# Performance work log

Hardware: AMD Instinct MI355X
Metric: run time of the kernel (lower is better)

## Reference

```python
"""Hybrid bidirectional encoder trunk (DEPTH layers) applied to two request batches with shared weights.

Inputs:
  x_prompt (BATCH, SEQ, D_MODEL), x_sample (DEC_BATCH, DEC_SEQ, D_MODEL), plus per-layer stacked weights.
Outputs:
  (y_prompt (BATCH, SEQ, D_MODEL), y_sample (DEC_BATCH, DEC_SEQ, D_MODEL)).

Per layer (sandwich RMSNorm around every sub-layer):
  x += 0.5 * post(SwiGLU_1(pre(x)))                      # macaron half-step FFN
  x += post(Mix(pre(x)))                                 # parallel gated token mixers
  x += 0.5 * post(SwiGLU_2(pre(x)))                      # macaron half-step FFN
Mix(u): one combined input projection -> [A: GQA + qk-RMSNorm + 2-D axial rotary,
  B: 2-D neighbourhood attention with relative-position bias, C: bidirectional chunked GLA,
  per-branch sigmoid gates]; each branch projected to D_MODEL, gated sum, one output projection.
"""
import jax, jax.numpy as jnp
from jax import lax
import numpy as np

D_MODEL = 2048
BATCH = 16
SEQ = 2048
DEPTH = 4
DEC_BATCH = 8
DEC_SEQ = 2048

GRID_W = 64
HEAD_DIM = 128
A_Q = D_MODEL // 2
A_HEADS = A_Q // HEAD_DIM
A_KV_HEADS = A_HEADS // 4
A_GROUP = A_HEADS // A_KV_HEADS
A_KV = A_KV_HEADS * HEAD_DIM
ROPE_THETA = 10000.0
Q_BLOCK = 128
B_W = D_MODEL // 4
B_HEADS = B_W // HEAD_DIM
NA_ROWS = 8
NA_COLS = 16
C_V = D_MODEL // 4
C_HEADS = 4
C_DV = C_V // C_HEADS
C_DK = C_DV // 2
C_K = C_HEADS * C_DK
C_RANK = 16
C_TAU = 16.0
C_CHUNK = 64
D_FF = 5632
EPS = 1e-6
N_BRANCH = 3

SPLITS = (A_Q, A_KV, A_KV,
          B_W, B_W, B_W,
          C_K, C_K, C_V, C_V,
          C_RANK, C_RANK,
          D_MODEL, D_MODEL, D_MODEL)
N_IN = sum(SPLITS)
SPLIT_IDX = tuple(int(i) for i in np.cumsum(SPLITS)[:-1])


def rms_norm(x, gain):
    x32 = x.astype(jnp.float32)
    y = x32 * lax.rsqrt(jnp.mean(x32 * x32, axis=-1, keepdims=True) + EPS)
    return (y * gain.astype(jnp.float32)).astype(x.dtype)


def swiglu(x, w_in, w_out):
    g, u = jnp.split(x @ w_in, 2, axis=-1)
    return (jax.nn.silu(g) * u) @ w_out


def axial_rope(n_tok):
    t = jnp.arange(n_tok)
    pos_r = (t // GRID_W).astype(jnp.float32)
    pos_c = (t % GRID_W).astype(jnp.float32)
    half = HEAD_DIM // 2
    inv = ROPE_THETA ** (-jnp.arange(0, half, 2, dtype=jnp.float32) / half)
    ang = jnp.concatenate([pos_r[:, None] * inv, pos_c[:, None] * inv], axis=-1)
    return jnp.cos(ang), jnp.sin(ang)


def apply_rope(x, cos, sin):
    xp = x.astype(jnp.float32).reshape(*x.shape[:-1], HEAD_DIM // 2, 2)
    x1, x2 = xp[..., 0], xp[..., 1]
    c = cos[None, :, None, :]
    s = sin[None, :, None, :]
    out = jnp.stack([x1 * c - x2 * s, x1 * s + x2 * c], axis=-1)
    return out.reshape(x.shape).astype(x.dtype)


def mixer_a(q, k, v, qk_gain, cos, sin):
    bsz, n_tok, _ = q.shape
    q = q.reshape(bsz, n_tok, A_HEADS, HEAD_DIM)
    k = k.reshape(bsz, n_tok, A_KV_HEADS, HEAD_DIM)
    v = v.reshape(bsz, n_tok, A_KV_HEADS, HEAD_DIM)
    q = apply_rope(rms_norm(q, qk_gain[0]), cos, sin)
    k = apply_rope(rms_norm(k, qk_gain[1]), cos, sin)
    n_blk = n_tok // Q_BLOCK
    qb_all = q.reshape(bsz, n_blk, Q_BLOCK, A_KV_HEADS, A_GROUP, HEAD_DIM).transpose(1, 0, 2, 3, 4, 5)
    scale = HEAD_DIM ** -0.5

    def block(qb):
        s = jnp.einsum('bqkgd,bskd->bkgqs', qb, k, preferred_element_type=jnp.float32) * scale
        p = jax.nn.softmax(s, axis=-1).astype(v.dtype)
        return jnp.einsum('bkgqs,bskd->bqkgd', p, v)

    o = lax.map(block, qb_all)
    return o.transpose(1, 0, 2, 3, 4, 5).reshape(bsz, n_tok, A_Q)


def mixer_b(q, k, v, rpb):
    bsz, n_tok, _ = q.shape
    rows = n_tok // GRID_W
    wr = min(NA_ROWS, rows)
    q = q.reshape(bsz, rows, GRID_W, B_HEADS, HEAD_DIM) * (HEAD_DIM ** -0.5)
    k = k.reshape(bsz, rows, GRID_W, B_HEADS, HEAD_DIM)
    v = v.reshape(bsz, rows, GRID_W, B_HEADS, HEAD_DIM)
    cols = jnp.arange(GRID_W)
    col_start = jnp.clip(cols - NA_COLS // 2, 0, GRID_W - NA_COLS)
    col_idx = col_start[:, None] + jnp.arange(NA_COLS)[None, :]
    dc = col_idx - cols[:, None] + (NA_COLS - 1)

    def row_block(r):
        rs = jnp.clip(r - wr // 2, 0, rows - wr)
        kb = lax.dynamic_slice_in_dim(k, rs, wr, axis=1)
        vb = lax.dynamic_slice_in_dim(v, rs, wr, axis=1)
        kw = kb[:, :, col_idx]
        vw = vb[:, :, col_idx]
        dr = rs + jnp.arange(wr) - r + (NA_ROWS - 1)
        bias = rpb[:, dr[:, None, None], dc[None, :, :]]
        qr = lax.dynamic_index_in_dim(q, r, axis=1, keepdims=False)
        s = jnp.einsum('bqhd,bwqjhd->bhqwj', qr, kw, preferred_element_type=jnp.float32)
        s = s + bias.transpose(0, 2, 1, 3)[None].astype(jnp.float32)
        p = jax.nn.softmax(s.reshape(bsz, B_HEADS, GRID_W, wr * NA_COLS), axis=-1)
        p = p.reshape(bsz, B_HEADS, GRID_W, wr, NA_COLS).astype(v.dtype)
        return jnp.einsum('bhqwj,bwqjhd->bqhd', p, vw)

    o = lax.map(row_block, jnp.arange(rows))
    return o.transpose(1, 0, 2, 3, 4).reshape(bsz, n_tok, B_W)


def gla_scan(q, k, v, g):
    bsz, n_tok, n_h, dk = q.shape
    dv = v.shape[-1]
    n_ch = n_tok // C_CHUNK

    def to_chunks(t):
        return t.reshape(bsz, n_ch, C_CHUNK, n_h, t.shape[-1]).transpose(1, 0, 3, 2, 4)

    mask = jnp.tril(jnp.ones((C_CHUNK, C_CHUNK), dtype=bool))

    def step(state, inp):
        qi, ki, vi, gi = inp
        b = jnp.cumsum(gi, axis=-2)
        diff = b[:, :, :, None, :] - b[:, :, None, :, :]
        decay = jnp.exp(jnp.where(mask[:, :, None], diff, -jnp.inf))
        attn = jnp.einsum('bhid,bhjd,bhijd->bhij', qi, ki, decay)
        o = jnp.einsum('bhij,bhjv->bhiv', attn, vi) + jnp.einsum('bhid,bhdv->bhiv', qi * jnp.exp(b), state)
        b_last = b[:, :, -1:, :]
        state = jnp.exp(b_last[:, :, 0, :, None]) * state + jnp.einsum('bhjd,bhjv->bhdv', ki * jnp.exp(b_last - b), vi)
        return state, o

    state0 = jnp.zeros((bsz, n_h, dk, dv), jnp.float32)
    _, o = lax.scan(step, state0, (to_chunks(q), to_chunks(k), to_chunks(v), to_chunks(g)))
    return o.transpose(1, 0, 3, 2, 4).reshape(bsz, n_tok, n_h, dv)


def mixer_c(xq, xk, xv, xog, lr_f, lr_b, w_decay, b_decay, onorm):
    bsz, n_tok, _ = xq.shape
    f32 = jnp.float32
    q = xq.astype(f32).reshape(bsz, n_tok, C_HEADS, C_DK) * (C_DK ** -0.5)
    k = xk.astype(f32).reshape(bsz, n_tok, C_HEADS, C_DK)
    v = xv.astype(f32).reshape(bsz, n_tok, C_HEADS, C_DV)

    def log_decay(lr, w2, b2):
        z = lr.astype(f32) @ w2.astype(f32) + b2.astype(f32)
        return (jax.nn.log_sigmoid(z) / C_TAU).reshape(bsz, n_tok, C_HEADS, C_DK)

    g_f = log_decay(lr_f, w_decay[0], b_decay[0])
    g_b = log_decay(lr_b, w_decay[1], b_decay[1])
    flip = lambda t: jnp.flip(t, axis=1)
    o_f = gla_scan(q, k, v, g_f)
    o_b = flip(gla_scan(flip(q), flip(k), flip(v), flip(g_b)))
    o = rms_norm(o_f + o_b, onorm).reshape(bsz, n_tok, C_V)
    o = o * jax.nn.silu(xog.astype(f32))
    return o.astype(xq.dtype)


def token_mixing(u, w_in, gate_bias, qk_norm_a, rpb_b, w_decay_c, b_decay_c, onorm_c,
                 w_br_a, w_br_b, w_br_c, w_out, cos, sin):
    proj = u @ w_in
    (aq, ak, av, bq, bk, bv, cq, ck, cv, cog, clf, clb, ga, gb, gc) = jnp.split(proj, SPLIT_IDX, axis=-1)
    ya = mixer_a(aq, ak, av, qk_norm_a, cos, sin) @ w_br_a
    yb = mixer_b(bq, bk, bv, rpb_b) @ w_br_b
    yc = mixer_c(cq, ck, cv, cog, clf, clb, w_decay_c, b_decay_c, onorm_c) @ w_br_c
    merged = (jax.nn.sigmoid(ga + gate_bias[0]) * ya
              + jax.nn.sigmoid(gb + gate_bias[1]) * yb
              + jax.nn.sigmoid(gc + gate_bias[2]) * yc)
    return merged @ w_out


def trunk(x, norm_gains, w_in, gate_bias, qk_norm_a, rpb_b, w_decay_c, b_decay_c, onorm_c,
          w_br_a, w_br_b, w_br_c, w_out, w_ffn1_in, w_ffn1_out, w_ffn2_in, w_ffn2_out):
    cos, sin = axial_rope(x.shape[1])
    for l in range(DEPTH):
        ng = norm_gains[l]
        x = x + 0.5 * rms_norm(swiglu(rms_norm(x, ng[0]), w_ffn1_in[l], w_ffn1_out[l]), ng[1])
        mix = token_mixing(rms_norm(x, ng[2]), w_in[l], gate_bias[l], qk_norm_a[l], rpb_b[l],
                           w_decay_c[l], b_decay_c[l], onorm_c[l], w_br_a[l], w_br_b[l], w_br_c[l],
                           w_out[l], cos, sin)
        x = x + rms_norm(mix, ng[3])
        x = x + 0.5 * rms_norm(swiglu(rms_norm(x, ng[4]), w_ffn2_in[l], w_ffn2_out[l]), ng[5])
    return x


def setup_inputs(seed: int = 0) -> dict:
    key = jax.random.key(seed)
    ks = jax.random.split(key, 20)
    f32 = jnp.float32

    def dense(k, shape, fan_in):
        return jax.random.normal(k, shape, f32) * (fan_in ** -0.5)

    return {
        "x_prompt": jax.random.normal(ks[0], (BATCH, SEQ, D_MODEL), f32),
        "x_sample": jax.random.normal(ks[1], (DEC_BATCH, DEC_SEQ, D_MODEL), f32),
        "norm_gains": 1.0 + 0.02 * jax.random.normal(ks[2], (DEPTH, 6, D_MODEL), f32),
        "w_in": dense(ks[3], (DEPTH, D_MODEL, N_IN), D_MODEL),
        "gate_bias": 0.02 * jax.random.normal(ks[4], (DEPTH, N_BRANCH, D_MODEL), f32),
        "qk_norm_a": 1.0 + 0.02 * jax.random.normal(ks[5], (DEPTH, 2, HEAD_DIM), f32),
        "rpb_b": 0.1 * jax.random.normal(ks[6], (DEPTH, B_HEADS, 2 * NA_ROWS - 1, 2 * NA_COLS - 1), f32),
        "w_decay_c": dense(ks[7], (DEPTH, 2, C_RANK, C_K), C_RANK),
        "b_decay_c": 0.1 * jax.random.normal(ks[8], (DEPTH, 2, C_K), f32),
        "onorm_c": 1.0 + 0.02 * jax.random.normal(ks[9], (DEPTH, C_DV), f32),
        "w_br_a": dense(ks[10], (DEPTH, A_Q, D_MODEL), A_Q),
        "w_br_b": dense(ks[11], (DEPTH, B_W, D_MODEL), B_W),
        "w_br_c": dense(ks[12], (DEPTH, C_V, D_MODEL), C_V),
        "w_out": dense(ks[13], (DEPTH, D_MODEL, D_MODEL), D_MODEL),
        "w_ffn1_in": dense(ks[14], (DEPTH, D_MODEL, 2 * D_FF), D_MODEL),
        "w_ffn1_out": dense(ks[15], (DEPTH, D_FF, D_MODEL), D_FF),
        "w_ffn2_in": dense(ks[16], (DEPTH, D_MODEL, 2 * D_FF), D_MODEL),
        "w_ffn2_out": dense(ks[17], (DEPTH, D_FF, D_MODEL), D_FF),
    }


def reference(x_prompt, x_sample, norm_gains, w_in, gate_bias, qk_norm_a, rpb_b, w_decay_c, b_decay_c,
              onorm_c, w_br_a, w_br_b, w_br_c, w_out, w_ffn1_in, w_ffn1_out, w_ffn2_in, w_ffn2_out):
    y_prompt = trunk(x_prompt, norm_gains, w_in, gate_bias, qk_norm_a, rpb_b, w_decay_c, b_decay_c, onorm_c,
                     w_br_a, w_br_b, w_br_c, w_out, w_ffn1_in, w_ffn1_out, w_ffn2_in, w_ffn2_out)
    y_sample = trunk(x_sample, norm_gains, w_in, gate_bias, qk_norm_a, rpb_b, w_decay_c, b_decay_c, onorm_c,
                     w_br_a, w_br_b, w_br_c, w_out, w_ffn1_in, w_ffn1_out, w_ffn2_in, w_ffn2_out)
    return (y_prompt, y_sample)
```

## Files before the change

kernel.hip:

```cpp
#include <hip/hip_runtime.h>
#include <cstdio>
#include <cstdint>

#ifndef ONE_LAUNCH
#define ONE_LAUNCH 1
#endif
#ifndef WGM_FI
#define WGM_FI 4
#endif
#ifndef WGM_FO
#define WGM_FO 2
#endif
#ifndef WGM_M1
#define WGM_M1 4
#endif
#ifndef WGM_M45
#define WGM_M45 4
#endif
#ifndef ATT_DUP
#define ATT_DUP 0
#endif
#ifndef DUP_MASK
#define DUP_MASK 0u
#endif
// ... 19 lines not shown
constexpr int NGATE = 6144;
constexpr int NIN = 10784, NIN_PAD = 11008;
constexpr int C_AQ = 0, C_AK = 1024, C_AV = 1280, C_BQ = 1536, C_BK = 2048, C_BV = 2560, C_CQ = 3072, C_CK = 3328, C_CV = 3584, C_OG = 4096;
constexpr int C_OC = 3072;
constexpr float EPS = 1e-6f;

constexpr size_t MiB = 1u << 20;
constexpr size_t WS_CTL = 0, CTL_BYTES = 1 * MiB;
constexpr size_t WS_WIN = 2 * MiB;
constexpr size_t WS_WF1I = 45 * MiB;
constexpr size_t WS_WF1O = 89 * MiB;
constexpr size_t WS_WF2I = 111 * MiB;
constexpr size_t WS_WF2O = 155 * MiB;
constexpr size_t WS_WBRA = 177 * MiB;
constexpr size_t WS_WBRB = 181 * MiB;
constexpr size_t WS_WBRC = 183 * MiB;
constexpr size_t WS_WOUT = 185 * MiB;
constexpr size_t WS_XN = 193 * MiB;
constexpr size_t WS_BIG = 385 * MiB;
constexpr size_t WS_PROJ = WS_BIG;
constexpr size_t WS_GATES = WS_BIG + 432 * MiB;
constexpr size_t WS_LR = WS_BIG + 1008 * MiB;
constexpr size_t WS_H = WS_BIG;
constexpr size_t WS_Y = WS_BIG + 528 * MiB;
constexpr size_t WS_OFB = WS_BIG + 1014 * MiB;
constexpr size_t WS_MG = WS_OFB + 48 * MiB;
constexpr size_t WS_RSTD = WS_MG + 192 * MiB;
constexpr size_t WS_OA = WS_RSTD + 1 * MiB;
constexpr int LDOM = 2048, OM_B = 1024, OM_C = 1536;
constexpr size_t WS_END = WS_OA + 192 * MiB;
constexpr int CW_Q = 32768;
static_assert(WS_Y + (size_t)M * D * 4 <= WS_LR, "Y inside GATES region");
constexpr int CW_BAR = 4096;

__device__ __forceinline__ unsigned cvt_pk_bf16(float lo, float hi) { unsigned r; asm volatile("v_cvt_pk_bf16_f32 %0, %1, %2" : "=v"(r) : "v"(lo), "v"(hi)); return r; }
__device__ __forceinline__ float bflo(unsigned w) { return __uint_as_float(w << 16); }
__device__ __forceinline__ float bfhi(unsigned w) { return __uint_as_float(w & 0xffff0000u); }
__device__ __forceinline__ float bf2f(bf16_t v) { return __uint_as_float(((unsigned)v) << 16); }
__device__ __forceinline__ bf16_t f2bf(float f) { unsigned u = __float_as_uint(f); return (bf16_t)((u + 0x7fffu + ((u >> 16) & 1u)) >> 16); }
__device__ __forceinline__ float wave_sum(float v) {
#pragma unroll
    for (int o = 1; o < 64; o <<= 1) v += __shfl_xor(v, o);
    return v;
}
__device__ __forceinline__ float wave_max(float v) {
#pragma unroll
    for (int o = 1; o < 64; o <<= 1) v = fmaxf(v, __shfl_xor(v, o));
    return v;
}
__device__ __forceinline__ int opaque_tid() { int t = threadIdx.x; asm volatile("" : "+v"(t)); return t; }
__device__ __forceinline__ unsigned char* opq(unsigned char* p) { asm volatile("" : "+s"(p)); return p; }
__device__ __forceinline__ const float* lds_ptr(volatile LAS unsigned long long* tab, int i) { const unsigned long long v = tab[i];
    const unsigned lo = __builtin_amdgcn_readfirstlane((unsigned)v), hi = __builtin_amdgcn_readfirstlane((unsigned)(v >> 32)); return (const float*)(((unsigned long long)hi << 32) | lo); }
#define LDS_WAIT() asm volatile("s_waitcnt lgkmcnt(0)" ::: "memory")
#define VM_WAIT() asm volatile("s_waitcnt vmcnt(0)" ::: "memory")

namespace pg8 {
constexpr int BM = 256, BK = 64, HALF = 128, HTB = HALF * BK * 2, STAGE_BYTES = 8 * HTB, NXCD = 8;
__host__ __device__ __forceinline__ int lds_byte(int r, int c) { const int st = (r >> 4) * 2 + (c >> 5), rr = r & 15, cc = c & 31, ob = rr * 64 + cc * 2; return st * 1024 + (ob ^ (((ob >> 9) & 1) << 5)); }
__host__ __device__ __forceinline__ void stage_rc(int b, int& R, int& C) { const int st = b / 1024, sb = b % 1024, swz = sb ^ (((sb >> 9) & 1) << 5); R = (st >> 1) * 16 + swz / 64; C = (st & 1) * 32 + (swz % 64) / 2; }
__host__ __device__ __forceinline__ int perm32(int rho) { const int n = rho >> 4, i = rho & 15; return 8 * (i >> 2) + 4 * n + (i & 3); }

struct Unit { int pm, pn; };
struct Gemm { const bf16_t* A; const bf16_t* Bt; int M, N, K, lda; };

struct StaticOrder {
// ... 297 lines not shown
    u32x4 w = {r0[0], r1[0], r0[1], r1[1]}; OUT = *reinterpret_cast<bf16x8*>(&w); } while (0)
  PK4(p0, 0, pa0); PK4(p0, 8, pa1); PK4(p1, 0, pa2); PK4(p1, 8, pa3);
#undef PK4
}
__device__ __forceinline__ void qkt(f32x16& p0, f32x16& p1, const bf16_t* Ks, const bf16x8* qr, int r32, int hi) {
  p0 = f32x16{}; p1 = f32x16{};
#pragma unroll
  for (int d0 = 0; d0 < 8; ++d0) { int cb = (d0 * 16 + hi * 8) * 2;
    bf16x8 b0 = *reinterpret_cast<const bf16x8*>((const char*)Ks + KSWZ(r32, cb));
    bf16x8 b1 = *reinterpret_cast<const bf16x8*>((const char*)Ks + KSWZ(32 + r32, cb));
    p0 = __builtin_amdgcn_mfma_f32_32x32x16_bf16(b0, qr[d0], p0, 0, 0, 0);
    p1 = __builtin_amdgcn_mfma_f32_32x32x16_bf16(b1, qr[d0], p1, 0, 0, 0); }
}
__device__ __forceinline__ int v_st(int k, int c) { const int kk = (k & ~0xC) | ((k & 4) << 1) | ((k & 8) >> 1); return ((kk >> 3) * 4 + (c >> 5)) * 512 + ((kk & 7) * 32 + (c & 31)) * 2; }
__device__ __forceinline__ int v_rd_base(int lane) { return ((lane & 3) << 3) | (((lane >> 2) & 3) << 6) | (((lane >> 4) & 1) << 5) | (((lane >> 5) & 1) << 8); }
constexpr int v_rd_off(int d0, int ks, int half) { return d0 * 512 + ks * 4096 + half * 2048; }
template <int OFF> __device__ __forceinline__ s16x4 tr_read(int vb) {
  s16x4 r; asm volatile("ds_read_b64_tr_b16 %0, %1 offset:%2" : "=&v"(r) : "v"(vb), "i"(OFF) : "memory"); return r;
}
template <int D0> __device__ __forceinline__ void pv_one(f32x16& od, int vb, bf16x8 pa0, bf16x8 pa1, bf16x8 pa2, bf16x8 pa3) {
  const s16x4 l0 = tr_read<v_rd_off(D0, 0, 0)>(vb), h0 = tr_read<v_rd_off(D0, 0, 1)>(vb), l1 = tr_read<v_rd_off(D0, 1, 0)>(vb), h1 = tr_read<v_rd_off(D0, 1, 1)>(vb);
  const s16x4 l2 = tr_read<v_rd_off(D0, 2, 0)>(vb), h2 = tr_read<v_rd_off(D0, 2, 1)>(vb), l3 = tr_read<v_rd_off(D0, 3, 0)>(vb), h3 = tr_read<v_rd_off(D0, 3, 1)>(vb);
  asm volatile("s_waitcnt lgkmcnt(0)" ::: "memory"); SBAR();
#define PK(L, H) (bf16x8){L[0], L[1], L[2], L[3], H[0], H[1], H[2], H[3]}
  od = __builtin_amdgcn_mfma_f32_32x32x16_bf16(pa0, PK(l0, h0), od, 0, 0, 0);
  od = __builtin_amdgcn_mfma_f32_32x32x16_bf16(pa1, PK(l1, h1), od, 0, 0, 0);
  od = __builtin_amdgcn_mfma_f32_32x32x16_bf16(pa2, PK(l2, h2), od, 0, 0, 0);
  od = __builtin_amdgcn_mfma_f32_32x32x16_bf16(pa3, PK(l3, h3), od, 0, 0, 0);
#undef PK
}
__device__ __forceinline__ void pv_d0(f32x16* o, int vb, bf16x8 pa0, bf16x8 pa1, bf16x8 pa2, bf16x8 pa3) {
  pv_one<0>(o[0], vb, pa0, pa1, pa2, pa3); pv_one<1>(o[1], vb, pa0, pa1, pa2, pa3); pv_one<2>(o[2], vb, pa0, pa1, pa2, pa3); pv_one<3>(o[3], vb, pa0, pa1, pa2, pa3);
}
__device__ __forceinline__ void attn_dense_body(const bf16_t* Qb, const bf16_t* __restrict__ Kh, const bf16_t* __restrict__ Vh, bf16_t* Ob, int seq, char* lds) {
  const int tid = opaque_tid(), wid = tid >> 6, lane = tid & 63, r32 = lane & 31, hi = lane >> 5;
  bf16_t* V_lds = (bf16_t*)lds; bf16_t* K_lds = (bf16_t*)(lds + 2 * SHM_V);
  float* ws = (float*)(lds + 2 * SHM_V + 2 * SHM_K) + wid * 64; float* li_l = ws; float* al_l = ws + 32;
  float m_reg = -1e30f, l_reg = 0; f32x16 o[4] = {}; bf16x8 qr[8];
  const bf16_t* Qw = Qb + (long)(wid * QBLK + r32) * LD + hi * 8;
#pragma unroll
  for (int d0 = 0; d0 < 8; ++d0) qr[d0] = *reinterpret_cast<const bf16x8*>(Qw + d0 * 16);
  const int sr = tid >> 4, sc = (tid & 15) * 8, vst0 = v_st(sr, sc), vst1 = v_st(32 + sr, sc);
  const int vb0 = (int)(uintptr_t)V_lds + v_rd_base(lane);
  struct { bf16x8 vs0, vs1, ks0, ks1; } sr_[1];
#define SLOAD(i, k0) do { sr_[i].vs0 = *reinterpret_cast<const bf16x8*>(&Vh[(long)((k0) + sr) * LD + sc]); sr_[i].vs1 = *reinterpret_cast<const bf16x8*>(&Vh[(long)((k0) + 32 + sr) * LD + sc]); \
    sr_[i].ks0 = *reinterpret_cast<const bf16x8*>(&Kh[(long)((k0) + sr) * LD + sc]); sr_[i].ks1 = *reinterpret_cast<const bf16x8*>(&Kh[(long)((k0) + 32 + sr) * LD + sc]); } while (0)
#define SWRITE(b, i) do { *(bf16x8*)((char*)V_lds + (b) * SHM_V + vst0) = sr_[i].vs0;          \
    *(bf16x8*)((char*)V_lds + (b) * SHM_V + vst1) = sr_[i].vs1; int kc = sc * 2;               \
    *(bf16x8*)((char*)K_lds + (b) * SHM_K + KSWZ(sr, kc)) = sr_[i].ks0;                       \
    *(bf16x8*)((char*)K_lds + (b) * SHM_K + KSWZ(32 + sr, kc)) = sr_[i].ks1; } while (0)
#define SWAIT() asm volatile("s_waitcnt vmcnt(0)" ::: "memory")
#define RESC(a) do { if (__any((a) < 1.f)) { if (hi == 0) al_l[r32] = (a); asm volatile("s_waitcnt lgkmcnt(0)" ::: "memory"); \
    _Pragma("unroll") for (int d = 0; d < 4; ++d) _Pragma("unroll") for (int r = 0; r < 16; ++r) o[d][r] *= al_l[crow(r, hi)]; } } while (0)
  f32x16 pA0, pA1, pB0, pB1; float mnA, mnB, alA, alB; bf16x8 pa0, pa1, pa2, pa3; const int NT = seq / KVBLK;
  constexpr int SE = 0, SO = 0;
  SLOAD(SE, 0); asm volatile("s_waitcnt vmcnt(0)" ::: "memory"); SWRITE(0, SE); __syncthreads();
  qkt(pA0, pA1, K_lds, qr, r32, hi); partialSM(pA0, pA1, m_reg, mnA, alA);
  SLOAD(SO, KVBLK);
  SWAIT(); SWRITE(1, SO); __syncthreads();
  for (int j = 1; j + 1 < NT; j += 2) {
    SBAR(); qkt(pB0, pB1, (bf16_t*)((char*)K_lds + SHM_K), qr, r32, hi);
    finishSM(pA0, pA1, alA, l_reg, pa0, pa1, pa2, pa3); SBAR();
    SLOAD(SO, (j + 1) * KVBLK); SBAR();
    pv_d0(o, vb0, pa0, pa1, pa2, pa3); partialSM(pB0, pB1, m_reg, mnB, alB);
    __syncthreads(); SWAIT(); SWRITE(0, SE);
    RESC(alB); __syncthreads();
    SBAR(); qkt(pA0, pA1, K_lds, qr, r32, hi);
    finishSM(pB0, pB1, alB, l_reg, pa0, pa1, pa2, pa3); SBAR();
    SLOAD(SE, (j + 2) * KVBLK); SBAR();
    pv_d0(o, vb0 + (int)SHM_V, pa0, pa1, pa2, pa3); partialSM(pA0, pA1, m_reg, mnA, alA);
    __syncthreads(); SWAIT(); SWRITE(1, SO);
    RESC(alA); __syncthreads();
  }
  SBAR(); qkt(pB0, pB1, (bf16_t*)((char*)K_lds + SHM_K), qr, r32, hi);
// ... 137 lines not shown
        if (r < 2 * I_FO) { const int which = r / I_FO; r -= which * I_FO; const int nb = r % (D / 32), kb = r / (D / 32);
            transpose_item(which ? w.f2o : w.f1o, D, FF, kb * 64, nb * 32, (bf16_t*)(ws + (which ? WS_WF2O : WS_WF1O)), nb * 32, scr, lane); continue; } r -= 2 * I_FO;
        if (r < I_BA) { const int nb = r % (D / 32), kb = r / (D / 32);
            transpose_item(w.w_bra, D, 1024, kb * 64, nb * 32, (bf16_t*)(ws + WS_WBRA), nb * 32, scr, lane, nullptr, LDOM); continue; } r -= I_BA;
        if (r < 2 * I_BB) { const int which = r / I_BB; r -= which * I_BB; const int nb = r % (D / 32), kb = r / (D / 32);
            transpose_item(which ? w.w_brc : w.w_brb, D, 512, kb * 64, nb * 32, (bf16_t*)(ws + WS_WBRA) + (which ? OM_C : OM_B), nb * 32, scr, lane, nullptr, LDOM); continue; } r -= 2 * I_BB;
        { const int nb = r % (D / 32), kb = r / (D / 32);
            transpose_item(w.w_out, D, D, kb * 64, nb * 32, (bf16_t*)(ws + WS_WOUT), nb * 32, scr, lane); }
    }
}
__device__ __forceinline__ void phase_norm(bf16_t* XB, const bf16_t* Y, float* RSTD, float* OUT, const float* gpost, float coef, int gw, int NGW, int lane) {
    for (int m = gw; m < M; m += NGW) {
        const u32x2* xr = (const u32x2*)(XB + (size_t)m * D) + lane; const u32x2* yr = (const u32x2*)(Y + (size_t)m * D) + lane;
        f32x4 x[8], y[8]; float s = 0.f;
#pragma unroll
        for (int j = 0; j < 8; ++j) { const u32x2 t = yr[64 * j], q = xr[64 * j]; y[j] = (f32x4){bflo(t.x), bfhi(t.x), bflo(t.y), bfhi(t.y)}; x[j] = (f32x4){bflo(q.x), bfhi(q.x), bflo(q.y), bfhi(q.y)};
            s += (y[j].x * y[j].x + y[j].y * y[j].y) + (y[j].z * y[j].z + y[j].w * y[j].w); }
        const float rstd = coef * (1.0f / sqrtf(wave_sum(s) * (1.0f / D) + EPS));
        float s2 = 0.f;
#pragma unroll
        for (int j = 0; j < 8; ++j) { const f32x4 g = ((const f32x4*)gpost)[lane + 64 * j]; x[j] = x[j] + y[j] * g * rstd; s2 += (x[j].x * x[j].x + x[j].y * x[j].y) + (x[j].z * x[j].z + x[j].w * x[j].w); }
        if (OUT) { f32x4* xo = (f32x4*)(OUT + (size_t)m * D) + lane;
#pragma unroll
            for (int j = 0; j < 8; ++j) xo[64 * j] = x[j];
        } else {
            u32x2* o8 = (u32x2*)(XB + (size_t)m * D) + lane;
#pragma unroll
            for (int j = 0; j < 8; ++j) { u32x2 w; w.x = cvt_pk_bf16(x[j].x, x[j].y); w.y = cvt_pk_bf16(x[j].z, x[j].w); o8[64 * j] = w; }
            const float r2 = 1.0f / sqrtf(wave_sum(s2) * (1.0f / D) + EPS);
            if (lane == 0) RSTD[m] = r2;
        }
    }
}
__device__ __forceinline__ void phase_prep(bf16_t* PROJ, const float* qk_gain  , LAS unsigned char* lds, int gw, int NGW, int tid, int lane) {
    LAS f32x2* cs = (LAS f32x2*)lds;
    for (int i = tid; i < 2048; i += 512) { const int pos = i >> 5, mi = i & 31; const float inv = powf(10000.0f, -(float)mi / 32.0f); float s, c; sincosf((float)pos * inv, &s, &c); cs[i] = (f32x2){c, s}; }
    __syncthreads();
    const float gq0 = qk_gain[2 * lane], gq1 = qk_gain[2 * lane + 1], gk0 = qk_gain[128 + 2 * lane], gk1 = qk_gain[128 + 2 * lane + 1];
    for (int m = gw; m < M; m += NGW) {
        const int t = m & (SEQ - 1), pr = t >> 6, pc = t & 63;
        const f32x2 c_s = cs[((lane < 32) ? pr : pc) * 32 + (lane & 31)];
        unsigned* row = (unsigned*)(PROJ + (size_t)m * NPROJ);
        unsigned v[10];
#pragma unroll
        for (int h = 0; h < 10; ++h) v[h] = row[h * 64 + lane];
#pragma unroll
        for (int h = 0; h < 10; ++h) {
            const float x1 = bflo(v[h]), x2 = bfhi(v[h]);
            const float rstd = 1.0f / sqrtf(wave_sum(x1 * x1 + x2 * x2) * (1.0f / 128.0f) + EPS);
            const float n1 = x1 * rstd * (h < 8 ? gq0 : gk0), n2 = x2 * rstd * (h < 8 ? gq1 : gk1);
            row[h * 64 + lane] = cvt_pk_bf16(n1 * c_s.x - n2 * c_s.y, n1 * c_s.y + n2 * c_s.x);
        }
    }
    __syncthreads();
}
__device__ __forceinline__ void tr_pair(unsigned base, int pitch, int row0, int col0, int lane, s16x4& lo, s16x4& hi) {
    const int g = lane >> 4, i = lane & 15;
    const unsigned addr = base + (unsigned)((row0 + 4 * g + (i >> 2)) * pitch + (col0 + 4 * (i & 3)) * 2);
    asm volatile("ds_read_b64_tr_b16 %0, %1" : "=&v"(lo) : "v"(addr) : "memory");
    asm volatile("ds_read_b64_tr_b16 %0, %1" : "=&v"(hi) : "v"(addr + (unsigned)(16 * pitch)) : "memory");
}
#define TR_JOIN(L, H) ((bf16x8){L[0], L[1], L[2], L[3], H[0], H[1], H[2], H[3]})
__device__ __forceinline__ bf16x8 pack8(const float* x) { u32x4 w; w.x = cvt_pk_bf16(x[0], x[1]); w.y = cvt_pk_bf16(x[2], x[3]); w.z = cvt_pk_bf16(x[4], x[5]); w.w = cvt_pk_bf16(x[6], x[7]); return *reinterpret_cast<bf16x8*>(&w); }
__device__ __forceinline__ void na_unit(const bf16_t* PROJ, bf16_t* OB  , LAS unsigned char* lds, int u) {
    const int tid = opaque_tid(), lane = tid & 63, w = __builtin_amdgcn_readfirstlane(tid >> 6);
    constexpr int PV = 272, O_V = 0, O_RPB = 2 * 64 * PV;
    LAS float* rpbs = (LAS float*)(lds + O_RPB);
    const unsigned lbase = (unsigned)(uintptr_t)lds;
    const int ib = w & 3, vh = w >> 2;
    {
        int lane_o = lane; asm volatile("" : "+v"(lane_o));
        const int g = lane_o >> 4, li = lane_o & 15;
        const int r = u & 31, h = (u >> 5) & 3, b = u >> 7;
        const int rs = min(max(r - 4, 0), 24);
        const int c = 16 * ib + li, cs0 = min(max(c - 8, 0), 48);
        const size_t tq = (size_t)b * SEQ + r * 64 + c;
        bf16x8 qf[4];
#pragma unroll
        for (int ks = 0; ks < 4; ++ks) qf[ks] = *(const bf16x8*)(PROJ + tq * NPROJ + C_BQ + h * 128 + 32 * ks + 8 * g);
        int jbv[4], dcv[4];
#pragma unroll
        for (int rr = 0; rr < 4; ++rr) { const int km = 4 * g + rr; jbv[rr] = (cs0 + 15 - km) >> 4; dcv[rr] = 16 * jbv[rr] + km - c + 15; }
        f32x4 o[4];
#pragma unroll
        for (int vt = 0; vt < 4; ++vt) o[vt] = (f32x4){0.f, 0.f, 0.f, 0.f};
        float m_run = -1e30f, l_run = 0.f;
        const int sr = tid >> 4, sc = (tid & 15) * 8;
// ... 249 lines not shown
constexpr int NGP = 1 + DEPTH * NPH;
struct Args { const float* in[18]; float* out; unsigned char* ws; int gp_lo, gp_hi; };

typedef decltype(__builtin_amdgcn_kernarg_segment_ptr()) kargp_t;
__device__ __forceinline__ unsigned long long karg_q(int byte_off) { kargp_t p_ = __builtin_amdgcn_kernarg_segment_ptr(); asm volatile("" : "+s"(p_));
    return *(const unsigned long long __attribute__((address_space(4)))*)((const char __attribute__((address_space(4)))*)p_ + byte_off); }
__global__ void __launch_bounds__(512, 2) fwd(Args args) {
    extern __shared__ __attribute__((aligned(16))) unsigned char lds_raw[];
    LAS unsigned char* const lds0 = (LAS unsigned char*)lds_raw;
    const int G0 = gridDim.x, wg0 = blockIdx.x;
#define PENV LAS unsigned char* lds = lds0; int G = G0, wg = wg0; asm volatile("" : "+s"(lds), "+s"(G), "+s"(wg)); const int NGW = G * 8; (void)NGW; (void)lds; (void)wg
    volatile LAS unsigned* MISC = (volatile LAS unsigned*)(lds0 + MISC_OFF);
    volatile LAS unsigned long long* PT = (volatile LAS unsigned long long*)(lds0 + PTAB_OFF);
    { const int t0 = threadIdx.x;
      for (int u = t0; u < (LDS_BYTES - LDSCTL_OFF) / 4; u += 512) ((LAS unsigned*)(lds0 + LDSCTL_OFF))[u] = 0u;
      __syncthreads();
      __syncthreads(); }
#if ONE_LAUNCH
    constexpr int lo = 0, hi = NGP;
#else
    const int lo = args.gp_lo, hi = args.gp_hi;
#endif
    XcdBarrier bar; bar.bar = (unsigned*)(args.ws + WS_CTL) + CW_BAR; bar.x = 0; bar.st = nullptr;
    if (hi - lo > 1) bar = xcd_barrier_setup((unsigned*)(args.ws + WS_CTL) + CW_BAR, MISC + 8);
#define SEAM(gp) do { if ((gp) + 1 < hi) xcd_barrier(bar); } while (0)
#define INP(i) ((const float*)(const GAS float*)karg_q(8 * (i)))
#define WSP() ((unsigned char*)(GAS unsigned char*)karg_q(8 * 19))
#define XP() ((float*)(GAS float*)karg_q(8 * 18))
#define TIDS() PENV; const int tid = opaque_tid(), lane = tid & 63, wave = __builtin_amdgcn_readfirstlane(tid >> 6), gw = wg * 8 + wave; (void)tid; (void)lane; (void)wave; (void)gw

    if (((PHASE_MASK >> 31) & 1u) && lo <= 0 && 0 < hi) {
        TIDS(); unsigned char* ws = WSP(); bf16_t* XB = (bf16_t*)(ws + WS_XN); float* RSTD = (float*)(ws + WS_RSTD);
        LayerW w; w.w_in = INP(3); w.w_bra = INP(10); w.w_brb = INP(11); w.w_brc = INP(12); w.w_out = INP(13); w.f1i = INP(14); w.f1o = INP(15); w.f2i = INP(16); w.f2o = INP(17); w.ng = INP(2);
        phase_weights(w, ws, lds, gw, NGW, wave, lane);
        const float* xp = INP(0); const float* xs = INP(1);
        for (int m = gw; m < M; m += NGW) {
            const float* src = m < 16 * SEQ ? xp + (size_t)m * D : xs + (size_t)(m - 16 * SEQ) * D;
            const f32x4* xr = (const f32x4*)src + lane; f32x4 x[8]; float s = 0.f;
#pragma unroll
            for (int j = 0; j < 8; ++j) { x[j] = xr[64 * j]; s += (x[j].x * x[j].x + x[j].y * x[j].y) + (x[j].z * x[j].z + x[j].w * x[j].w); }
            u32x2* o8 = (u32x2*)(XB + (size_t)m * D) + lane;
#pragma unroll
            for (int j = 0; j < 8; ++j) { u32x2 wv; wv.x = cvt_pk_bf16(x[j].x, x[j].y); wv.y = cvt_pk_bf16(x[j].z, x[j].w); o8[64 * j] = wv; }
            const float rstd = 1.0f / sqrtf(wave_sum(s) * (1.0f / D) + EPS);
            if (lane == 0) RSTD[m] = rstd;
        }
        SEAM(0);
    }
    for (int l = 0; l < DEPTH; ++l) {
        const int gp0 = 1 + l * NPH;
        if (gp0 + NPH <= lo || gp0 >= hi) continue;
#define IN(p) (((PHASE_MASK >> (p)) & 1u) && lo <= gp0 + (p) && gp0 + (p) < hi)
#define FFN_PAIR(ff, pa, pb) do { \
        if (IN(pa)) { PENV; unsigned char* ws = WSP(); pg8::Gemm g{(const bf16_t*)(ws + WS_XN), (const bf16_t*)(ws + ((ff) ? WS_WF2I : WS_WF1I)), M, 2 * FF, D, D}; pg8::StaticOrder S; S.init(M, 2 * FF, G, wg, WGM_FI); \
            pg8::EpiSwiGLU E{(bf16_t*)(ws + WS_H), (const float*)(ws + WS_RSTD)}; pg8::gemm_phase<pg8::EpiSwiGLU, pg8::StaticOrder, true, true>(lds, g, S, E); if ((DUP_MASK >> (pa)) & 1u) pg8::gemm_phase<pg8::EpiSwiGLU, pg8::StaticOrder, true, true>(lds, g, S, E); SEAM(gp0 + (pa)); } \
        if (IN(pb)) { PENV; unsigned char* ws = WSP(); pg8::Gemm g{(const bf16_t*)(ws + WS_H), (const bf16_t*)(ws + ((ff) ? WS_WF2O : WS_WF1O)), M, D, FF, FF}; pg8::StaticOrder S; S.init(M, D, G, wg, WGM_FO); \
            pg8::EpiBf16Plain E{(bf16_t*)(ws + WS_Y), D}; pg8::gemm_phase<pg8::EpiBf16Plain, pg8::StaticOrder, true, true>(lds, g, S, E); if ((DUP_MASK >> (pb)) & 1u) pg8::gemm_phase<pg8::EpiBf16Plain, pg8::StaticOrder, true, true>(lds, g, S, E); SEAM(gp0 + (pb)); } } while (0)
#define NORM_PHASE(p, ipost, coef, last) do { if (IN(p)) { TIDS(); unsigned char* ws = WSP(); const float* ng = INP(2) + (size_t)l * 6 * D; \
            phase_norm((bf16_t*)(ws + WS_XN), (const bf16_t*)(ws + WS_Y), (float*)(ws + WS_RSTD), (last) ? XP() : nullptr, ng + (ipost) * D, (coef), gw, NGW, lane);

        FFN_PAIR(0, P_F1A, P_F1B);
        NORM_PHASE(P_N1, 1, 0.5f, false) SEAM(gp0 + P_N1); } } while (0);
        if (IN(P_M1)) { PENV;
            unsigned char* ws = WSP();
            pg8::Gemm g{(const bf16_t*)(ws + WS_XN), (const bf16_t*)(ws + WS_WIN), M, NIN_PAD, D, D}; pg8::StaticOrder S; S.init(M, NIN_PAD, G, wg, WGM_M1);
            pg8::EpiProj E{(bf16_t*)(ws + WS_PROJ), (u32x4*)(ws + WS_GATES), (float*)(ws + WS_LR), INP(4) + (size_t)l * 3 * D, (const float*)(ws + WS_RSTD)};
            pg8::gemm_phase<pg8::EpiProj, pg8::StaticOrder, true, true>(lds, g, S, E);
            if ((DUP_MASK >> P_M1) & 1u) pg8::gemm_phase<pg8::EpiProj, pg8::StaticOrder, true, true>(lds, g, S, E);
            SEAM(gp0 + P_M1);
        }
        if (IN(P_PREP)) {
            { TIDS(); unsigned char* ws = WSP(); phase_prep((bf16_t*)(ws + WS_PROJ), INP(5) + (size_t)l * 256, lds, gw, NGW, tid, lane); }
            SEAM(gp0 + P_PREP);
        }
        if (IN(P_ATT)) { PENV;
            unsigned char* ws = WSP(); bf16_t* PROJ = (bf16_t*)(ws + WS_PROJ);
            const int ngrp = (G % 8 == 0) ? 8 : 1, xg = wg % ngrp, slot = wg / ngrp, per = G / ngrp;
            for (int gu = slot; gu < 96 / ngrp; gu += per) { const int U = xg * (96 / ngrp) + gu;
                gla_seq_unit(PROJ, (const float*)(ws + WS_LR), INP(7) + (size_t)l * 2 * 16 * 256, INP(8) + (size_t)l * 512, (bf16_t*)(ws + WS_OFB), (bf16_t*)(ws + WS_OA) + OM_C, INP(9) + (size_t)l * 128, lds, U >> 2, U & 3); }
            na_load_bias(INP(6) + (size_t)l * 4 * 15 * 31, lds);
            unsigned* head = (unsigned*)(ws + WS_CTL) + CW_Q + (l * 8 + xg) * 64;
            const int n_att = 1536 / ngrp, n_na = 3072 / ngrp;
            LAS unsigned* qslot = (LAS unsigned*)(lds + MISC_OFF + 64);
            for (;;) {
                __syncthreads();
                if (threadIdx.x == 0) *qslot = __hip_atomic_fetch_add(head, 1u, __ATOMIC_RELAXED, __HIP_MEMORY_SCOPE_AGENT);
                __syncthreads();
                const int idx = __builtin_amdgcn_readfirstlane((int)*(volatile LAS unsigned*)qslot);
                if (idx >= n_att * (1 + ATT_DUP) + n_na) break;
                if (idx < n_att * (1 + ATT_DUP)) { const int idx0 = idx; const int idx = idx0 % n_att;
                    const int rnd = idx >> 5, mem = idx & 31, grp = (ngrp == 8) ? rnd * 8 + xg : rnd;
                    const int b = grp >> 1, kvh = grp & 1, h = kvh * 4 + (mem >> 3), qb = mem & 7;
                    const size_t rowq = (size_t)b * SEQ + qb * 256, rowk = (size_t)b * SEQ;
                    bf16_t* Qp = PROJ + rowq * NPROJ + C_AQ + h * 128;
                    att::attn_dense_body(Qp, PROJ + rowk * NPROJ + C_AK + kvh * 128, PROJ + rowk * NPROJ + C_AV + kvh * 128, (bf16_t*)(ws + WS_OA) + rowq * LDOM + h * 128, SEQ, (char*)lds_raw + 49152);
                } else {
                    na_unit(PROJ, (bf16_t*)(ws + WS_OA) + OM_B, lds, xg * n_na + (idx - n_att * (1 + ATT_DUP)));
                }
            }
            SEAM(gp0 + P_GLA);
        }
        if (IN(P_M4)) { PENV;
            unsigned char* ws = WSP();
            pg8::Gemm g{(const bf16_t*)(ws + WS_OA), (const bf16_t*)(ws + WS_WBRA), M, D, LDOM, LDOM}; pg8::StaticOrder S; S.init(M, D, G, wg, WGM_M45);
            pg8::EpiMerge3 E{(const u32x4*)(ws + WS_GATES), (bf16_t*)(ws + WS_MG)};
            pg8::gemm_phase<pg8::EpiMerge3, pg8::StaticOrder, true, true>(lds, g, S, E);
            if ((DUP_MASK >> P_M4) & 1u) pg8::gemm_phase<pg8::EpiMerge3, pg8::StaticOrder, true, true>(lds, g, S, E);
            SEAM(gp0 + P_M4);
        }
        if (IN(P_M5)) { PENV;
            unsigned char* ws = WSP();
            pg8::Gemm g{(const bf16_t*)(ws + WS_MG), (const bf16_t*)(ws + WS_WOUT), M, D, D, D}; pg8::StaticOrder S; S.init(M, D, G, wg, WGM_M45);
            pg8::EpiBf16Plain E{(bf16_t*)(ws + WS_Y), D};
            pg8::gemm_phase<pg8::EpiBf16Plain, pg8::StaticOrder, true, true>(lds, g, S, E);
            if ((DUP_MASK >> P_M5) & 1u) pg8::gemm_phase<pg8::EpiBf16Plain, pg8::StaticOrder, true, true>(lds, g, S, E);
            SEAM(gp0 + P_M5);
        }
        NORM_PHASE(P_N2, 3, 1.0f, false) SEAM(gp0 + P_N2); } } while (0);
        FFN_PAIR(1, P_F2A, P_F2B);
        NORM_PHASE(P_N3, 5, 0.5f, (l + 1 == DEPTH))
            if (l + 1 < DEPTH) { LayerW w; w.w_in = INP(3) + (size_t)(l + 1) * D * NIN; w.w_bra = INP(10) + (size_t)(l + 1) * 1024 * D; w.w_brb = INP(11) + (size_t)(l + 1) * 512 * D; w.w_brc = INP(12) + (size_t)(l + 1) * 512 * D;
                w.w_out = INP(13) + (size_t)(l + 1) * D * D; w.f1i = INP(14) + (size_t)(l + 1) * D * 2 * FF; w.f1o = INP(15) + (size_t)(l + 1) * FF * D; w.f2i = INP(16) + (size_t)(l + 1) * D * 2 * FF; w.f2o = INP(17) + (size_t)(l + 1) * FF * D; w.ng = INP(2) + (size_t)(l + 1) * 6 * D;
                phase_weights(w, ws, lds, gw, NGW, wave, lane); if ((DUP_MASK >> 20) & 1u) phase_weights(w, ws, lds, gw, NGW, wave, lane); }
            SEAM(gp0 + P_N3); } } while (0);
#undef FFN_PAIR
#undef NORM_PHASE
#undef IN
    }
// ... 29 lines not shown
```

Baseline: 35.09 ms.

## Fuse Q norm+rope into attention, replace prep phase barrier with K-ready counter

```diff
diff --git a/kernel.hip b/kernel.hip
--- a/kernel.hip
+++ b/kernel.hip
@@ -75,6 +75,8 @@
 constexpr int CW_Q = 32768;
 static_assert(WS_Y + (size_t)M * D * 4 <= WS_LR, "Y inside GATES region");
 constexpr int CW_BAR = 4096;
+constexpr int CW_KRDY = 49152;
+constexpr size_t ROPE_OFF = 524288;
 
 __device__ __forceinline__ unsigned cvt_pk_bf16(float lo, float hi) { unsigned r; asm volatile("v_cvt_pk_bf16_f32 %0, %1, %2" : "=v"(r) : "v"(lo), "v"(hi)); return r; }
 __device__ __forceinline__ float bflo(unsigned w) { return __uint_as_float(w << 16); }
@@ -438,7 +440,7 @@
 __device__ __forceinline__ void pv_d0(f32x16* o, int vb, bf16x8 pa0, bf16x8 pa1, bf16x8 pa2, bf16x8 pa3) {
   pv_one<0>(o[0], vb, pa0, pa1, pa2, pa3); pv_one<1>(o[1], vb, pa0, pa1, pa2, pa3); pv_one<2>(o[2], vb, pa0, pa1, pa2, pa3); pv_one<3>(o[3], vb, pa0, pa1, pa2, pa3);
 }
-__device__ __forceinline__ void attn_dense_body(const bf16_t* Qb, const bf16_t* __restrict__ Kh, const bf16_t* __restrict__ Vh, bf16_t* Ob, int seq, char* lds) {
+__device__ __forceinline__ void attn_dense_body(const bf16_t* Qb, const bf16_t* __restrict__ Kh, const bf16_t* __restrict__ Vh, bf16_t* Ob, int seq, char* lds, const float* qgain  , const f32x2* cs  , int t0  ) {
   const int tid = opaque_tid(), wid = tid >> 6, lane = tid & 63, r32 = lane & 31, hi = lane >> 5;
   bf16_t* V_lds = (bf16_t*)lds; bf16_t* K_lds = (bf16_t*)(lds + 2 * SHM_V);
   float* ws = (float*)(lds + 2 * SHM_V + 2 * SHM_K) + wid * 64; float* li_l = ws; float* al_l = ws + 32;
@@ -446,6 +448,26 @@
   const bf16_t* Qw = Qb + (long)(wid * QBLK + r32) * LD + hi * 8;
 #pragma unroll
   for (int d0 = 0; d0 < 8; ++d0) qr[d0] = *reinterpret_cast<const bf16x8*>(Qw + d0 * 16);
+  {
+    float ss = 0.f;
+#pragma unroll
+    for (int d0 = 0; d0 < 8; ++d0) { const u32x4 w = *reinterpret_cast<const u32x4*>(&qr[d0]);
+      ss += (bflo(w.x) * bflo(w.x) + bfhi(w.x) * bfhi(w.x)) + (bflo(w.y) * bflo(w.y) + bfhi(w.y) * bfhi(w.y)) + (bflo(w.z) * bflo(w.z) + bfhi(w.z) * bfhi(w.z)) + (bflo(w.w) * bflo(w.w) + bfhi(w.w) * bfhi(w.w)); }
+    { auto rr = __builtin_amdgcn_permlane32_swap(__float_as_uint(ss), __float_as_uint(ss), false, false); ss = __uint_as_float(rr[0]) + __uint_as_float(rr[1]); }
+    const float rstd = 1.0f / sqrtf(ss * (1.0f / 128.0f) + EPS);
+    const int t = t0 + wid * QBLK + r32, pr = t >> 6, pc = t & 63;
+#pragma unroll
+    for (int d0 = 0; d0 < 8; ++d0) {
+      const f32x4 g0 = *(const f32x4*)(qgain + d0 * 16 + hi * 8) * rstd, g1 = *(const f32x4*)(qgain + d0 * 16 + hi * 8 + 4) * rstd;
+      const f32x4* cp = (const f32x4*)(cs + ((d0 < 4) ? pr : pc) * 32 + (d0 & 3) * 8 + hi * 4); const f32x4 ca = cp[0], cb = cp[1];
+      const u32x4 w = *reinterpret_cast<const u32x4*>(&qr[d0]); u32x4 o;
+      { const float n1 = bflo(w.x) * g0[0], n2 = bfhi(w.x) * g0[1]; o.x = cvt_pk_bf16(n1 * ca[0] - n2 * ca[1], n1 * ca[1] + n2 * ca[0]); }
+      { const float n1 = bflo(w.y) * g0[2], n2 = bfhi(w.y) * g0[3]; o.y = cvt_pk_bf16(n1 * ca[2] - n2 * ca[3], n1 * ca[3] + n2 * ca[2]); }
+      { const float n1 = bflo(w.z) * g1[0], n2 = bfhi(w.z) * g1[1]; o.z = cvt_pk_bf16(n1 * cb[0] - n2 * cb[1], n1 * cb[1] + n2 * cb[0]); }
+      { const float n1 = bflo(w.w) * g1[2], n2 = bfhi(w.w) * g1[3]; o.w = cvt_pk_bf16(n1 * cb[2] - n2 * cb[3], n1 * cb[3] + n2 * cb[2]); }
+      qr[d0] = *reinterpret_cast<const bf16x8*>(&o);
+    }
+  }
   const int sr = tid >> 4, sc = (tid & 15) * 8, vst0 = v_st(sr, sc), vst1 = v_st(32 + sr, sc);
   const int vb0 = (int)(uintptr_t)V_lds + v_rd_base(lane);
   struct { bf16x8 vs0, vs1, ks0, ks1; } sr_[1];
@@ -649,27 +671,21 @@
         }
     }
 }
-__device__ __forceinline__ void phase_prep(bf16_t* PROJ, const float* qk_gain  , LAS unsigned char* lds, int gw, int NGW, int tid, int lane) {
-    LAS f32x2* cs = (LAS f32x2*)lds;
-    for (int i = tid; i < 2048; i += 512) { const int pos = i >> 5, mi = i & 31; const float inv = powf(10000.0f, -(float)mi / 32.0f); float s, c; sincosf((float)pos * inv, &s, &c); cs[i] = (f32x2){c, s}; }
-    __syncthreads();
-    const float gq0 = qk_gain[2 * lane], gq1 = qk_gain[2 * lane + 1], gk0 = qk_gain[128 + 2 * lane], gk1 = qk_gain[128 + 2 * lane + 1];
-    for (int m = gw; m < M; m += NGW) {
-        const int t = m & (SEQ - 1), pr = t >> 6, pc = t & 63;
-        const f32x2 c_s = cs[((lane < 32) ? pr : pc) * 32 + (lane & 31)];
-        unsigned* row = (unsigned*)(PROJ + (size_t)m * NPROJ);
-        unsigned v[10];
-#pragma unroll
-        for (int h = 0; h < 10; ++h) v[h] = row[h * 64 + lane];
-#pragma unroll
-        for (int h = 0; h < 10; ++h) {
-            const float x1 = bflo(v[h]), x2 = bfhi(v[h]);
-            const float rstd = 1.0f / sqrtf(wave_sum(x1 * x1 + x2 * x2) * (1.0f / 128.0f) + EPS);
-            const float n1 = x1 * rstd * (h < 8 ? gq0 : gk0), n2 = x2 * rstd * (h < 8 ? gq1 : gk1);
-            row[h * 64 + lane] = cvt_pk_bf16(n1 * c_s.x - n2 * c_s.y, n1 * c_s.y + n2 * c_s.x);
-        }
-    }
-    __syncthreads();
+__device__ __forceinline__ void prep_k(bf16_t* PROJ, const float* qk_gain  , const f32x2* cs  , int gw, int NGW, int lane) {
+    const float gk0 = qk_gain[128 + 2 * lane], gk1 = qk_gain[128 + 2 * lane + 1];
+    for (int m0 = gw; m0 < M; m0 += 4 * NGW) {
+        unsigned v[4][2]; f32x2 c_s[4];
+#pragma unroll
+        for (int i = 0; i < 4; ++i) { const int m = m0 + i * NGW; if (m < M) { const int t = m & (SEQ - 1), pr = t >> 6, pc = t & 63;
+            const unsigned* row = (const unsigned*)(PROJ + (size_t)m * NPROJ + C_AK); v[i][0] = row[lane]; v[i][1] = row[64 + lane]; c_s[i] = cs[((lane < 32) ? pr : pc) * 32 + (lane & 31)]; } }
+#pragma unroll
+        for (int i = 0; i < 4; ++i) { const int m = m0 + i * NGW; if (m < M) { unsigned* row = (unsigned*)(PROJ + (size_t)m * NPROJ + C_AK);
+#pragma unroll
+            for (int h = 0; h < 2; ++h) { const float x1 = bflo(v[i][h]), x2 = bfhi(v[i][h]);
+                const float rstd = 1.0f / sqrtf(wave_sum(x1 * x1 + x2 * x2) * (1.0f / 128.0f) + EPS);
+                const float n1 = x1 * rstd * gk0, n2 = x2 * rstd * gk1;
+                row[h * 64 + lane] = cvt_pk_bf16(n1 * c_s[i].x - n2 * c_s[i].y, n1 * c_s[i].y + n2 * c_s[i].x); } } }
+    }
 }
 __device__ __forceinline__ void tr_pair(unsigned base, int pitch, int row0, int col0, int lane, s16x4& lo, s16x4& hi) {
     const int g = lane >> 4, i = lane & 15;
@@ -985,6 +1001,8 @@
     if (((PHASE_MASK >> 31) & 1u) && lo <= 0 && 0 < hi) {
         TIDS(); unsigned char* ws = WSP(); bf16_t* XB = (bf16_t*)(ws + WS_XN); float* RSTD = (float*)(ws + WS_RSTD);
         LayerW w; w.w_in = INP(3); w.w_bra = INP(10); w.w_brb = INP(11); w.w_brc = INP(12); w.w_out = INP(13); w.f1i = INP(14); w.f1o = INP(15); w.f2i = INP(16); w.f2o = INP(17); w.ng = INP(2);
+        if (wg == 0) { f32x2* cs = (f32x2*)(ws + WS_CTL + ROPE_OFF);
+            for (int i = tid; i < 2048; i += 512) { const int pos = i >> 5, mi = i & 31; const float inv = powf(10000.0f, -(float)mi / 32.0f); float s, c; sincosf((float)pos * inv, &s, &c); cs[i] = (f32x2){c, s}; } }
         phase_weights(w, ws, lds, gw, NGW, wave, lane);
         const float* xp = INP(0); const float* xs = INP(1);
         for (int m = gw; m < M; m += NGW) {
@@ -1022,12 +1040,16 @@
             if ((DUP_MASK >> P_M1) & 1u) pg8::gemm_phase<pg8::EpiProj, pg8::StaticOrder, true, true>(lds, g, S, E);
             SEAM(gp0 + P_M1);
         }
-        if (IN(P_PREP)) {
-            { TIDS(); unsigned char* ws = WSP(); phase_prep((bf16_t*)(ws + WS_PROJ), INP(5) + (size_t)l * 256, lds, gw, NGW, tid, lane); }
-            SEAM(gp0 + P_PREP);
-        }
         if (IN(P_ATT)) { PENV;
             unsigned char* ws = WSP(); bf16_t* PROJ = (bf16_t*)(ws + WS_PROJ);
+            {
+                const int tid_k = opaque_tid(), lane_k = tid_k & 63, gw_k = wg * 8 + __builtin_amdgcn_readfirstlane(tid_k >> 6);
+                prep_k(PROJ, INP(5) + (size_t)l * 256, (const f32x2*)(ws + WS_CTL + ROPE_OFF), gw_k, G * 8, lane_k);
+                asm volatile("s_waitcnt vmcnt(0)" ::: "memory"); __syncthreads();
+                if (threadIdx.x == 0) { __builtin_amdgcn_fence(__ATOMIC_RELEASE, "agent"); asm volatile("s_waitcnt vmcnt(0)" ::: "memory");
+                    __hip_atomic_fetch_add((unsigned*)(ws + WS_CTL) + CW_KRDY + 64 * l, 1u, __ATOMIC_RELAXED, __HIP_MEMORY_SCOPE_AGENT); }
+            }
+            bool k_ready = false;
             const int ngrp = (G % 8 == 0) ? 8 : 1, xg = wg % ngrp, slot = wg / ngrp, per = G / ngrp;
             for (int gu = slot; gu < 96 / ngrp; gu += per) { const int U = xg * (96 / ngrp) + gu;
                 gla_seq_unit(PROJ, (const float*)(ws + WS_LR), INP(7) + (size_t)l * 2 * 16 * 256, INP(8) + (size_t)l * 512, (bf16_t*)(ws + WS_OFB), (bf16_t*)(ws + WS_OA) + OM_C, INP(9) + (size_t)l * 128, lds, U >> 2, U & 3); }
@@ -1046,7 +1068,12 @@
                     const int b = grp >> 1, kvh = grp & 1, h = kvh * 4 + (mem >> 3), qb = mem & 7;
                     const size_t rowq = (size_t)b * SEQ + qb * 256, rowk = (size_t)b * SEQ;
                     bf16_t* Qp = PROJ + rowq * NPROJ + C_AQ + h * 128;
-                    att::attn_dense_body(Qp, PROJ + rowk * NPROJ + C_AK + kvh * 128, PROJ + rowk * NPROJ + C_AV + kvh * 128, (bf16_t*)(ws + WS_OA) + rowq * LDOM + h * 128, SEQ, (char*)lds_raw + 49152);
+                    if (!k_ready) {
+                        if (threadIdx.x == 0) { unsigned* kc = (unsigned*)(ws + WS_CTL) + CW_KRDY + 64 * l; unsigned sp = 0u;
+                            while (__hip_atomic_load(kc, __ATOMIC_RELAXED, __HIP_MEMORY_SCOPE_AGENT) < (unsigned)G && ++sp < XB_SPIN_CAP) __builtin_amdgcn_s_sleep(1);
+                            __builtin_amdgcn_fence(__ATOMIC_ACQUIRE, "agent"); asm volatile("s_waitcnt vmcnt(0)" ::: "memory"); }
+                        __syncthreads(); k_ready = true; }
+                    att::attn_dense_body(Qp, PROJ + rowk * NPROJ + C_AK + kvh * 128, PROJ + rowk * NPROJ + C_AV + kvh * 128, (bf16_t*)(ws + WS_OA) + rowq * LDOM + h * 128, SEQ, (char*)lds_raw + 49152, INP(5) + (size_t)l * 256, (const f32x2*)(ws + WS_CTL + ROPE_OFF), qb * 256);
                 } else {
                     na_unit(PROJ, (bf16_t*)(ws + WS_OA) + OM_B, lds, xg * n_na + (idx - n_att * (1 + ATT_DUP)));
                 }
```

Result: no change. 34.84 ms (-0.7%).
